# Kernel tuning notes

Hardware: AMD Instinct MI355X
Metric: run time of the kernel (lower is better)

The kernel has to match this reference:

```python
import jax, jax.numpy as jnp
from jax import lax

D_MODEL = 1024
BATCH = 4
SEQ = 4096
DEPTH = 2
DEC_BATCH = 16
DEC_SEQ = 16
PAST_LEN = 4096

CHUNK = 64
Q_BLOCK = 128
EPS = 1e-6
A_CHUNK = 128
A_GROUPS = 4
A_GROUP_DIM = 128
A_HALF = A_GROUPS * A_GROUP_DIM
B_HEADS = 8
B_KV_HEADS = 2
B_HEAD_DIM = 64
B_TOPK_MAX = 256
IDX_HEADS = 8
IDX_DIM = 32
C_HEADS = 8
C_HEAD_DIM = 64
N_BRANCH = 3
D_FF = ((8 * D_MODEL // 3 + 255) // 256) * 256
PLE_DIM = 256
IN_COLS = (2 * A_HALF + (B_HEADS + 2 * B_KV_HEADS) * B_HEAD_DIM + IDX_HEADS * IDX_DIM + IDX_DIM
           + IDX_HEADS + 3 * C_HEADS * C_HEAD_DIM + N_BRANCH * D_MODEL)


def rms_norm(x, g):
    xf = x.astype(jnp.float32)
    y = xf * lax.rsqrt(jnp.mean(xf * xf, axis=-1, keepdims=True) + EPS)
    return (y * g.astype(jnp.float32)).astype(x.dtype)


def split_columns(z):
    sizes = (A_HALF, A_HALF, B_HEADS * B_HEAD_DIM, B_KV_HEADS * B_HEAD_DIM, B_KV_HEADS * B_HEAD_DIM,
             IDX_HEADS * IDX_DIM, IDX_DIM, IDX_HEADS, C_HEADS * C_HEAD_DIM, C_HEADS * C_HEAD_DIM,
             C_HEADS * C_HEAD_DIM, N_BRANCH * D_MODEL)
    offs, acc = [], 0
    for s in sizes[:-1]:
        acc += s
        offs.append(acc)
    return jnp.split(z, offs, axis=-1)


def to_blocks(a):
    b, s = a.shape[:2]
    return a.reshape(b, s // Q_BLOCK, Q_BLOCK, *a.shape[2:]).swapaxes(0, 1)


def from_blocks(o):
    nb, b, qb = o.shape[:3]
    return o.swapaxes(0, 1).reshape(b, nb * qb, *o.shape[3:])


def gmlp_spatial(u, v, ws, bias):
    b, t, _ = v.shape
    nc = -(-t // A_CHUNK)
    vp = jnp.pad(v, ((0, 0), (0, nc * A_CHUNK - t), (0, 0)))
    vp = vp.reshape(b, nc, A_CHUNK, A_GROUPS, A_GROUP_DIM)
    i = jnp.arange(A_CHUNK)
    mask = (i[None, :] // CHUNK) <= (i[:, None] // CHUNK)
    wm = jnp.where(mask[None], ws, 0)
    mixed = jnp.einsum('gij,bcjgd->bcigd', wm, vp) + bias.T[None, None, :, :, None]
    mixed = mixed.reshape(b, nc * A_CHUNK, A_HALF)[:, :t]
    return u * mixed


def dsa_attend(q, qi, wi, q_pos, k, v, ki, k_pos, topk):
    f32 = jnp.float32
    b, nq = q.shape[:2]
    dots = jnp.einsum('bqhe,ble->bqhl', qi.astype(f32), ki.astype(f32)) * (IDX_DIM ** -0.5)
    score = jnp.einsum('bqhl,bqh->bql', jax.nn.relu(dots), wi.astype(f32))
    admissible = (k_pos[None, :] // CHUNK) <= (q_pos[:, None] // CHUNK)
    score = jnp.where(admissible[None], score, -jnp.inf)
    _, idx = lax.top_k(score, topk)
    valid = (k_pos[idx] // CHUNK) <= (q_pos // CHUNK)[None, :, None]
    gather = jax.vmap(lambda a, ix: a[ix])
    k_sel = gather(k, idx).astype(f32)
    v_sel = gather(v, idx).astype(f32)
    qg = q.reshape(b, nq, B_KV_HEADS, B_HEADS // B_KV_HEADS, B_HEAD_DIM).astype(f32)
    logits = jnp.einsum('bqhgd,bqnhd->bqhgn', qg, k_sel) * (B_HEAD_DIM ** -0.5)
    logits = jnp.where(valid[:, :, None, None, :], logits, -jnp.inf)
    probs = jax.nn.softmax(logits, axis=-1)
    o = jnp.einsum('bqhgn,bqnhd->bqhgd', probs, v_sel)
    return o.reshape(b, nq, B_HEADS * B_HEAD_DIM).astype(q.dtype)


def dsa_prompt(q, qi, wi, k, v, ki):
    s = q.shape[1]
    topk = min(B_TOPK_MAX, s // 4)
    pos = jnp.arange(s)

    def blk(args):
        qb, qib, wib, pb = args
        return dsa_attend(qb, qib, wib, pb, k, v, ki, pos, topk)

    out = lax.map(blk, (to_blocks(q), to_blocks(qi), to_blocks(wi), pos.reshape(s // Q_BLOCK, Q_BLOCK)))
    return from_blocks(out)


def stick_breaking(q, q_pos, k, v, k_pos):
    f32 = jnp.float32
    b, nq = q.shape[:2]
    z = jnp.einsum('bqhd,blhd->bhql', q.astype(f32), k.astype(f32)) * (C_HEAD_DIM ** -0.5)
    mask = k_pos[None, :] < q_pos[:, None]
    log_stay = jnp.where(mask, jax.nn.log_sigmoid(-z), 0.0)
    after = lax.cumsum(log_stay, axis=3, reverse=True) - log_stay
    w = jnp.where(mask, jnp.exp(jax.nn.log_sigmoid(z) + after), 0.0)
    o = jnp.einsum('bhql,blhd->bqhd', w, v.astype(f32))
    return o.reshape(b, nq, C_HEADS * C_HEAD_DIM).astype(q.dtype)


def stick_prompt(q, k, v):
    s = q.shape[1]
    pos = jnp.arange(s)

    def blk(args):
        qb, pb = args
        return stick_breaking(qb, pb, k, v, pos)

    out = lax.map(blk, (to_blocks(q), pos.reshape(s // Q_BLOCK, Q_BLOCK)))
    return from_blocks(out)


def mix_projections(x, prm):
    bsz, t, _ = x.shape
    h = rms_norm(x, prm['norm_mix'])
    au, av, bq, bk, bv, iq, ik, iw, cq, ck, cv, gl = split_columns(h @ prm['w_in'])
    au = jax.nn.gelu(au)
    av = rms_norm(jax.nn.gelu(av), prm['a_vnorm'])
    bq = rms_norm(bq.reshape(bsz, t, B_HEADS, B_HEAD_DIM), prm['b_qnorm'])
    bk = rms_norm(bk.reshape(bsz, t, B_KV_HEADS, B_HEAD_DIM), prm['b_knorm'])
    bv = bv.reshape(bsz, t, B_KV_HEADS, B_HEAD_DIM)
    iq = iq.reshape(bsz, t, IDX_HEADS, IDX_DIM)
    iw = iw * (IDX_HEADS ** -0.5)
    cq = cq.reshape(bsz, t, C_HEADS, C_HEAD_DIM)
    ck = ck.reshape(bsz, t, C_HEADS, C_HEAD_DIM)
    cv = cv.reshape(bsz, t, C_HEADS, C_HEAD_DIM)
    gates = jax.nn.sigmoid(gl + prm['gate_bias']).reshape(bsz, t, N_BRANCH, D_MODEL)
    return au, av, bq, bk, bv, iq, ik, iw, cq, ck, cv, gates


def run_layer(x, p, prm, past):
    au, av, bq, bk, bv, iq, ik, iw, cq, ck, cv, gates = mix_projections(x, prm)
    oa = gmlp_spatial(au, av, prm['a_ws'], prm['a_bias'])
    if past is None:
        ob = dsa_prompt(bq, iq, iw, bk, bv, ik)
        oc = stick_prompt(cq, ck, cv)
    else:
        pbk, pbv, pik, pck, pcv = past
        t = x.shape[1]
        n_past = pbk.shape[1]
        n_keys = n_past + t
        k_pos = jnp.arange(n_keys)
        q_pos = n_past + jnp.arange(t)
        ob = dsa_attend(bq, iq, iw, q_pos,
                        jnp.concatenate([pbk, bk], axis=1), jnp.concatenate([pbv, bv], axis=1),
                        jnp.concatenate([pik, ik], axis=1), k_pos, min(B_TOPK_MAX, n_keys // 4))
        oc = stick_breaking(cq, q_pos, jnp.concatenate([pck, ck], axis=1),
                            jnp.concatenate([pcv, cv], axis=1), k_pos)
    merged = (gates[:, :, 0] * (oa @ prm['w_br_a']) + gates[:, :, 1] * (ob @ prm['w_br_b'])
              + gates[:, :, 2] * (oc @ prm['w_br_c']))
    x = x + merged @ prm['w_out']
    hf = rms_norm(x, prm['norm_ffn'])
    g, up = jnp.split(hf @ prm['w_ffn_in'], 2, axis=-1)
    x = x + (jax.nn.silu(g) * up) @ prm['w_ffn_out']
    ple_gate = jax.nn.sigmoid(rms_norm(x, prm['norm_ple']) @ prm['w_ple_gate'])
    x = x + ple_gate * (p @ prm['w_ple_proj'])
    return x, (bk, bv, ik, ck, cv, av)


def stack_layers(states, i):
    return jnp.stack([s[i] for s in states])


def setup_inputs(seed: int = 0) -> dict:
    key = jax.random.key(seed)
    ks = jax.random.split(key, 32)

    def nrm(k, shape, scale=1.0):
        return jax.random.normal(k, shape, jnp.float32) * scale

    def gain(k, shape):
        return 1.0 + nrm(k, shape, 0.01)

    return {
        'x_prompt': nrm(ks[0], (BATCH, SEQ, D_MODEL)),
        'x_sample': nrm(ks[1], (DEC_BATCH, DEC_SEQ, D_MODEL)),
        'cache_b_k': nrm(ks[2], (DEPTH, DEC_BATCH, PAST_LEN, B_KV_HEADS, B_HEAD_DIM)),
        'cache_b_v': nrm(ks[3], (DEPTH, DEC_BATCH, PAST_LEN, B_KV_HEADS, B_HEAD_DIM)),
        'cache_b_kidx': nrm(ks[4], (DEPTH, DEC_BATCH, PAST_LEN, IDX_DIM)),
        'cache_c_k': nrm(ks[5], (DEPTH, DEC_BATCH, PAST_LEN, C_HEADS, C_HEAD_DIM)),
        'cache_c_v': nrm(ks[6], (DEPTH, DEC_BATCH, PAST_LEN, C_HEADS, C_HEAD_DIM)),
        'p_prompt': nrm(ks[7], (DEPTH, BATCH, SEQ, PLE_DIM)),
        'p_sample': nrm(ks[8], (DEPTH, DEC_BATCH, DEC_SEQ, PLE_DIM)),
        'norm_mix': gain(ks[9], (DEPTH, D_MODEL)),
        'w_in': nrm(ks[10], (DEPTH, D_MODEL, IN_COLS), D_MODEL ** -0.5),
        'gate_bias': nrm(ks[11], (DEPTH, N_BRANCH * D_MODEL), 0.01),
        'a_vnorm': gain(ks[12], (DEPTH, A_HALF)),
        'a_ws': nrm(ks[13], (DEPTH, A_GROUPS, A_CHUNK, A_CHUNK), A_CHUNK ** -0.5),
        'a_bias': 1.0 + nrm(ks[14], (DEPTH, A_GROUPS, A_CHUNK), 0.1),
        'b_qnorm': gain(ks[15], (DEPTH, B_HEAD_DIM)),
        'b_knorm': gain(ks[16], (DEPTH, B_HEAD_DIM)),
        'w_br_a': nrm(ks[17], (DEPTH, A_HALF, D_MODEL), A_HALF ** -0.5),
        'w_br_b': nrm(ks[18], (DEPTH, B_HEADS * B_HEAD_DIM, D_MODEL), (B_HEADS * B_HEAD_DIM) ** -0.5),
        'w_br_c': nrm(ks[19], (DEPTH, C_HEADS * C_HEAD_DIM, D_MODEL), (C_HEADS * C_HEAD_DIM) ** -0.5),
        'w_out': nrm(ks[20], (DEPTH, D_MODEL, D_MODEL), D_MODEL ** -0.5),
        'norm_ffn': gain(ks[21], (DEPTH, D_MODEL)),
        'w_ffn_in': nrm(ks[22], (DEPTH, D_MODEL, 2 * D_FF), D_MODEL ** -0.5),
        'w_ffn_out': nrm(ks[23], (DEPTH, D_FF, D_MODEL), D_FF ** -0.5),
        'norm_ple': gain(ks[24], (DEPTH, D_MODEL)),
        'w_ple_gate': nrm(ks[25], (DEPTH, D_MODEL, D_MODEL), D_MODEL ** -0.5),
        'w_ple_proj': nrm(ks[26], (DEPTH, PLE_DIM, D_MODEL), PLE_DIM ** -0.5),
    }


def reference(x_prompt, x_sample, cache_b_k, cache_b_v, cache_b_kidx, cache_c_k, cache_c_v,
              p_prompt, p_sample, norm_mix, w_in, gate_bias, a_vnorm, a_ws, a_bias, b_qnorm, b_knorm,
              w_br_a, w_br_b, w_br_c, w_out, norm_ffn, w_ffn_in, w_ffn_out, norm_ple, w_ple_gate,
              w_ple_proj):
    yp, ys = x_prompt, x_sample
    new_p, new_s = [], []
    for l in range(DEPTH):
        prm = {
            'norm_mix': norm_mix[l], 'w_in': w_in[l], 'gate_bias': gate_bias[l],
            'a_vnorm': a_vnorm[l], 'a_ws': a_ws[l], 'a_bias': a_bias[l],
            'b_qnorm': b_qnorm[l], 'b_knorm': b_knorm[l],
            'w_br_a': w_br_a[l], 'w_br_b': w_br_b[l], 'w_br_c': w_br_c[l], 'w_out': w_out[l],
            'norm_ffn': norm_ffn[l], 'w_ffn_in': w_ffn_in[l], 'w_ffn_out': w_ffn_out[l],
            'norm_ple': norm_ple[l], 'w_ple_gate': w_ple_gate[l], 'w_ple_proj': w_ple_proj[l],
        }
        yp, st_p = run_layer(yp, p_prompt[l], prm, None)
        ys, st_s = run_layer(ys, p_sample[l], prm,
                             (cache_b_k[l], cache_b_v[l], cache_b_kidx[l], cache_c_k[l], cache_c_v[l]))
        new_p.append(st_p)
        new_s.append(st_s)
    return (yp, ys,
            stack_layers(new_p, 0), stack_layers(new_p, 1), stack_layers(new_p, 2),
            stack_layers(new_p, 3), stack_layers(new_p, 4),
            stack_layers(new_s, 0), stack_layers(new_s, 1), stack_layers(new_s, 2),
            stack_layers(new_s, 3), stack_layers(new_s, 4), stack_layers(new_s, 5))
```

## Files before the change

### kernel.hip

```cpp
#include <hip/hip_runtime.h>
#include <hip/hip_cooperative_groups.h>
#include <stdint.h>
#include <cstdio>
namespace cg = cooperative_groups;

typedef unsigned short bf16_t;
typedef short bf16x8 __attribute__((ext_vector_type(8)));
typedef float f32x4 __attribute__((ext_vector_type(4)));
typedef unsigned u32x4 __attribute__((ext_vector_type(4)));
typedef unsigned u32x2 __attribute__((ext_vector_type(2)));
#define DEVI __device__ __forceinline__

constexpr int DM = 1024, NPR = 16384, NSM = 256, MT = NPR + NSM, SEQ = 4096, PAST = 4096;
constexpr int NIN = 6784, INSRC = 6696, DFF = 2816, NFFI = 5632;
constexpr float EPS = 1e-6f;
constexpr int O_YP = 0;
constexpr int O_YS = O_YP + NPR * DM;
constexpr int O_BKP = O_YS + NSM * DM;
constexpr int O_BVP = O_BKP + 2 * NPR * 128;
constexpr int O_IKP = O_BVP + 2 * NPR * 128;
constexpr int O_CKP = O_IKP + 2 * NPR * 32;
constexpr int O_CVP = O_CKP + 2 * NPR * 512;
constexpr int O_BKS = O_CVP + 2 * NPR * 512;
constexpr int O_BVS = O_BKS + 2 * NSM * 128;
constexpr int O_IKS = O_BVS + 2 * NSM * 128;
constexpr int O_CKS = O_IKS + 2 * NSM * 32;
constexpr int O_CVS = O_CKS + 2 * NSM * 512;
constexpr int O_AVS = O_CVS + 2 * NSM * 512;

constexpr int SMEM_HALF = 35328;
#define XCD_BAR_WORDS 3456

struct Params {
    const float *x_prompt, *x_sample, *cache_b_k, *cache_b_v, *cache_b_kidx, *cache_c_k, *cache_c_v, *p_prompt, *p_sample;
    const float *norm_mix, *w_in, *gate_bias, *a_vnorm, *a_ws, *a_bias, *b_qnorm, *b_knorm, *w_br_a, *w_br_b, *w_br_c, *w_out;
    const float *norm_ffn, *w_ffn_in, *w_ffn_out, *norm_ple, *w_ple_gate, *w_ple_proj;
    float* out;
    bf16_t *Win, *Wa, *Wb, *Wc, *Wout, *Wffi, *Wffo, *Wpg, *Wpp, *WS;
    float* X;
    bf16_t *H, *AU, *AVp, *BQ, *BK, *BV, *IQ, *IK;
    float* IW;
    bf16_t *CQ, *CK, *CV, *G, *OA, *OB, *OC, *MG, *ACT, *P;
    unsigned* bar;
};

typedef const __attribute__((address_space(4))) Params* CP;
DEVI CP launder(CP q) { asm volatile("" : "+s"(q)); return q; }

DEVI int tid_() { int t = __builtin_amdgcn_workitem_id_x(); asm volatile("" : "+v"(t)); return t; }
typedef float f32x2_t __attribute__((ext_vector_type(2)));
typedef __bf16 bf16x2_t __attribute__((ext_vector_type(2)));
DEVI unsigned pk_bf16(float lo, float hi) { const f32x2_t v = {lo, hi}; return __builtin_bit_cast(unsigned, __builtin_convertvector(v, bf16x2_t)); }
DEVI float bf_lo(unsigned u) { return __uint_as_float(u << 16); }
DEVI float bf_hi(unsigned u) { return __uint_as_float(u & 0xffff0000u); }
DEVI void st_bf4(bf16_t* dst, f32x4 v) { u32x2 w; w.x = pk_bf16(v[0], v[1]); w.y = pk_bf16(v[2], v[3]); *(u32x2*)dst = w; }
DEVI float sigmoidf_(float x) { return __builtin_amdgcn_rcpf(1.0f + __expf(-x)); }
DEVI float gelu_tanh(float x) { float u = 0.7978845608028654f * (x + 0.044715f * x * x * x); return x * sigmoidf_(2.0f * u); }
DEVI f32x4 mfma16(bf16x8 a, bf16x8 b, f32x4 c) { return __builtin_amdgcn_mfma_f32_16x16x32_bf16(a, b, c, 0, 0, 0); }
DEVI bf16x8 pack8(f32x4 a, f32x4 b) {
    u32x4 w; w.x = pk_bf16(a[0], a[1]); w.y = pk_bf16(a[2], a[3]); w.z = pk_bf16(b[0], b[1]); w.w = pk_bf16(b[2], b[3]);
    return __builtin_bit_cast(bf16x8, w);
}
DEVI bf16x8 zero8() { u32x4 w = {0u, 0u, 0u, 0u}; return __builtin_bit_cast(bf16x8, w); }
DEVI void wave_sync() {
    __builtin_amdgcn_fence(__ATOMIC_RELEASE, "wavefront");
    __builtin_amdgcn_wave_barrier();
    __builtin_amdgcn_fence(__ATOMIC_ACQUIRE, "wavefront");
}
template <int CTRL> DEVI float dppf(float v) { return __builtin_bit_cast(float, __builtin_amdgcn_update_dpp(0, __builtin_bit_cast(int, v), CTRL, 0xf, 0xf, true)); }
template <int CTRL> DEVI int dppi(int v) { return __builtin_amdgcn_update_dpp(0, v, CTRL, 0xf, 0xf, true); }
DEVI float wave_sum(float v) {
    v += dppf<0xB1>(v); v += dppf<0x4E>(v); v += dppf<0x141>(v); v += dppf<0x140>(v);
    v += __shfl_xor(v, 16); v += __shfl_xor(v, 32);
    return v;
}
DEVI float wave_max(float v) {
    v = fmaxf(v, dppf<0xB1>(v)); v = fmaxf(v, dppf<0x4E>(v)); v = fmaxf(v, dppf<0x141>(v)); v = fmaxf(v, dppf<0x140>(v));
    v = fmaxf(v, __shfl_xor(v, 16)); v = fmaxf(v, __shfl_xor(v, 32));
    return v;
}
DEVI int wave_sum_i(int v) {
    v += dppi<0xB1>(v); v += dppi<0x4E>(v); v += dppi<0x141>(v); v += dppi<0x140>(v);
    v += __shfl_xor(v, 16); v += __shfl_xor(v, 32);
    return v;
}
DEVI int wave_min_i(int v) {
#pragma unroll
    for (int o = 1; o < 64; o <<= 1) { const int t = __shfl_xor(v, o); v = t < v ? t : v; }
    return v;
}
DEVI float* state_out(float* out, int offP, int offS, int l, int row, int W) {
    return (row < NPR) ? out + offP + (size_t)(l * NPR + row) * W : out + offS + (size_t)(l * NSM + (row - NPR)) * W;
}

typedef __attribute__((address_space(3))) unsigned char* LdsP;
template <int NT>
DEVI void gemm_acc(f32x4 (&acc)[4][NT], const bf16_t* __restrict__ A, int lda, const bf16_t* __restrict__ Bt, int ldb, int K, unsigned char* smem0, unsigned char* smem1) {
    const int tid = tid_(), lane = tid & 63, wid = __builtin_amdgcn_readfirstlane(tid >> 6), wr = wid >> 1, wc = wid & 1, fr = lane & 15, fq = lane >> 4;
    LdsP lds0 = (LdsP)smem0;
    LdsP lds1 = (LdsP)smem1;
    constexpr int ABYTES = 128 * 128;
    const int csw = (lane & 7) ^ (((wid & 1) << 2) | (lane >> 4));
    const int rl = wid * 8 + (lane >> 3);
    const bf16_t* Ag = A + (size_t)rl * lda + csw * 8;
    const bf16_t* Bg = Bt + (size_t)rl * ldb + csw * 8;
    const int sw = fr >> 1;
    const int aoff = (wr * 64 + fr) * 128;
    const int boff = ABYTES + (wc * (NT * 16) + fr) * 128;
    const int nk = K >> 6;
    __syncthreads();
#define GEMM_ISSUE(kt_, L_) do { \
        _Pragma("unroll") for (int i_ = 0; i_ < 4; ++i_) \
            __builtin_amdgcn_global_load_lds((const unsigned*)(Ag + (size_t)(32 * i_) * lda + (kt_) * 64), (__attribute__((address_space(3))) unsigned*)((L_) + wid * 1024 + i_ * 4096), 16, 0, 0); \
        _Pragma("unroll") for (int i_ = 0; i_ < NT; ++i_) \
            __builtin_amdgcn_global_load_lds((const unsigned*)(Bg + (size_t)(32 * i_) * ldb + (kt_) * 64), (__attribute__((address_space(3))) unsigned*)((L_) + ABYTES + wid * 1024 + i_ * 4096), 16, 0, 0); \
    } while (0)
#define GEMM_COMPUTE(L_) do { \
        _Pragma("unroll") for (int ks = 0; ks < 2; ++ks) { \
            const int co = ((ks * 4 + fq) ^ sw) << 4; \
            bf16x8 af[4], bfr[NT]; \
            _Pragma("unroll") for (int m = 0; m < 4; ++m) af[m] = *(const __attribute__((address_space(3))) bf16x8*)((L_) + aoff + m * 2048 + co); \
            _Pragma("unroll") for (int n = 0; n < NT; ++n) bfr[n] = *(const __attribute__((address_space(3))) bf16x8*)((L_) + boff + n * 2048 + co); \
            __builtin_amdgcn_s_setprio(1); \
            _Pragma("unroll") for (int m = 0; m < 4; ++m) \
                _Pragma("unroll") for (int n = 0; n < NT; ++n) acc[m][n] = mfma16(bfr[n], af[m], acc[m][n]); \
            __builtin_amdgcn_s_setprio(0); \
        } } while (0)
    GEMM_ISSUE(0, lds0);
    for (int kt = 0; kt < nk; kt += 2) {
        asm volatile("s_waitcnt vmcnt(0)" ::: "memory");
        __syncthreads();
        GEMM_ISSUE(kt + 1, lds1);
        GEMM_COMPUTE(lds0);
        asm volatile("s_waitcnt vmcnt(0)" ::: "memory");
        __syncthreads();
        if (kt + 2 < nk) GEMM_ISSUE(kt + 2, lds0);
        GEMM_COMPUTE(lds1);
    }
#undef GEMM_ISSUE
#undef GEMM_COMPUTE
}
template <int NT>
DEVI void zero_acc(f32x4 (&acc)[4][NT]) {
#pragma unroll
    for (int m = 0; m < 4; ++m)
#pragma unroll
        for (int n = 0; n < NT; ++n) acc[m][n] = (f32x4){0.f, 0.f, 0.f, 0.f};
}

struct TileMap {
    int x, j, J, nct, rows, full, remr, total;
    DEVI void init(int nrt, int nct_) {
        const int G = gridDim.x;
        nct = nct_;
        if ((G & 7) == 0) { x = blockIdx.x & 7; j = blockIdx.x >> 3; J = G >> 3; rows = (nrt - x + 7) >> 3; }
        else { x = -1; j = blockIdx.x; J = G; rows = nrt; }
        full = rows >> 3; remr = rows & 7; total = rows * nct;
    }
    DEVI void get(int v, int& rt, int& ct) const {
        int g = v / (8 * nct), ri;
        if (g < full) { const int rem = v - g * 8 * nct; ct = rem >> 3; ri = rem & 7; }
        else { g = full; const int rem = v - full * 8 * nct; ct = rem / remr; ri = rem - ct * remr; }
        const int lr = g * 8 + ri;
        rt = (x >= 0) ? x + 8 * lr : lr;
    }
};
// ... 8 lines not shown
    const int tid = tid_();
    {
        const int kk = tid >> 4, n4 = (tid & 15) * 4;
        const int src = map_col(mode, tn * 64 + n4);
        f32x4 v[8];
#pragma unroll
        for (int ps = 0; ps < 8; ++ps) {
            v[ps] = (f32x4){0.f, 0.f, 0.f, 0.f};
            if (src >= 0) v[ps] = __builtin_nontemporal_load((const f32x4*)(W + (size_t)(tk * 128 + ps * 16 + kk) * Nsrc + src));
        }
#pragma unroll
        for (int ps = 0; ps < 8; ++ps) {
            const int k = ps * 16 + kk;
            tile[k * 65 + n4 + 0] = v[ps][0]; tile[k * 65 + n4 + 1] = v[ps][1]; tile[k * 65 + n4 + 2] = v[ps][2]; tile[k * 65 + n4 + 3] = v[ps][3];
        }
    }
    __syncthreads();
    {
        const int n = tid & 63, kc = (tid >> 6) * 32;
        bf16_t* dst = Bt + (size_t)(tn * 64 + n) * K + tk * 128 + kc;
#pragma unroll
        for (int q = 0; q < 4; ++q) {
            u32x4 w;
            w.x = pk_bf16(tile[(kc + q * 8 + 0) * 65 + n], tile[(kc + q * 8 + 1) * 65 + n]);
            w.y = pk_bf16(tile[(kc + q * 8 + 2) * 65 + n], tile[(kc + q * 8 + 3) * 65 + n]);
            w.z = pk_bf16(tile[(kc + q * 8 + 4) * 65 + n], tile[(kc + q * 8 + 5) * 65 + n]);
            w.w = pk_bf16(tile[(kc + q * 8 + 6) * 65 + n], tile[(kc + q * 8 + 7) * 65 + n]);
            *(u32x4*)(dst + q * 8) = w;
        }
    }
    __syncthreads();
}

DEVI void norm_phase(const float* __restrict__ srcP, const float* __restrict__ srcS, const float* __restrict__ gain, bf16_t* __restrict__ H, float* __restrict__ Xcopy) {
    const int lane = tid_() & 63;
    const int gw = blockIdx.x * 4 + (tid_() >> 6), nw = gridDim.x * 4;
    f32x4 g4[4];
#pragma unroll
    for (int i = 0; i < 4; ++i) g4[i] = *(const f32x4*)(gain + i * 256 + lane * 4);
    for (int r = gw; r < MT; r += nw) {
        const float* src = (r < NPR) ? srcP + (size_t)r * DM : srcS + (size_t)(r - NPR) * DM;
        f32x4 v[4];
        float ss = 0.f;
#pragma unroll
        for (int i = 0; i < 4; ++i) { v[i] = *(const f32x4*)(src + i * 256 + lane * 4); ss += v[i][0] * v[i][0] + v[i][1] * v[i][1] + v[i][2] * v[i][2] + v[i][3] * v[i][3]; }
        ss = wave_sum(ss);
        const float rstd = rsqrtf(ss * (1.0f / DM) + EPS);
#pragma unroll
        for (int i = 0; i < 4; ++i) {
            st_bf4(H + (size_t)r * DM + i * 256 + lane * 4, v[i] * rstd * g4[i]);
            if (Xcopy) *(f32x4*)(Xcopy + (size_t)r * DM + i * 256 + lane * 4) = v[i];
        }
    }
}

DEVI void phase0(CP p, unsigned char* smem) {
    float* tile = (float*)smem;
    {
        constexpr int T0 = 848, T1 = T0 + 704, T2 = T1 + 352, T3 = T2 + 128, T4 = T3 + 128, T5 = T4 + 64, T6 = T5 + 64, T7 = T6 + 64, T8 = T7 + 32;
        for (int u = blockIdx.x; u < 2 * T8; u += gridDim.x) {
            const int l = u / T8, r = u - l * T8;
            if (r < T0)      { const int t = r;      conv_tile(p->w_in + (size_t)l * DM * INSRC, INSRC, DM, p->Win + (size_t)l * NIN * DM, 1, t % 106, t / 106, tile); }
            else if (r < T1) { const int t = r - T0; conv_tile(p->w_ffn_in + (size_t)l * DM * NFFI, NFFI, DM, p->Wffi + (size_t)l * NFFI * DM, 2, t % 88, t / 88, tile); }
            else if (r < T2) { const int t = r - T1; conv_tile(p->w_ffn_out + (size_t)l * DFF * DM, DM, DFF, p->Wffo + (size_t)l * DM * DFF, 0, t % 16, t / 16, tile); }
            else if (r < T3) { const int t = r - T2; conv_tile(p->w_out + (size_t)l * DM * DM, DM, DM, p->Wout + (size_t)l * DM * DM, 0, t % 16, t / 16, tile); }
            else if (r < T4) { const int t = r - T3; conv_tile(p->w_ple_gate + (size_t)l * DM * DM, DM, DM, p->Wpg + (size_t)l * DM * DM, 0, t % 16, t / 16, tile); }
            else if (r < T5) { const int t = r - T4; conv_tile(p->w_br_a + (size_t)l * 512 * DM, DM, 512, p->Wa + (size_t)l * DM * 512, 0, t % 16, t / 16, tile); }
            else if (r < T6) { const int t = r - T5; conv_tile(p->w_br_b + (size_t)l * 512 * DM, DM, 512, p->Wb + (size_t)l * DM * 512, 0, t % 16, t / 16, tile); }
            else if (r < T7) { const int t = r - T6; conv_tile(p->w_br_c + (size_t)l * 512 * DM, DM, 512, p->Wc + (size_t)l * DM * 512, 0, t % 16, t / 16, tile); }
            else             { const int t = r - T7; conv_tile(p->w_ple_proj + (size_t)l * 256 * DM, DM, 256, p->Wpp + (size_t)l * DM * 256, 0, t % 16, t / 16, tile); }
        }
    }
    const int gt = blockIdx.x * 256 + tid_(), nt = gridDim.x * 256;
    for (int e = gt; e < 2 * 4 * 128 * 128; e += nt) {
        const int j = e & 127, i = (e >> 7) & 127;
        const float v = ((j >> 6) <= (i >> 6)) ? p->a_ws[e] : 0.f;
        p->WS[e] = (bf16_t)(pk_bf16(v, 0.f) & 0xffffu);
    }
    for (int e = gt; e < 2 * MT * 64; e += nt) {
        const int c4 = (e & 63) * 4, r = (e >> 6) % MT, l = (e >> 6) / MT;
        const float* src = (r < NPR) ? p->p_prompt + ((size_t)(l * NPR + r)) * 256 + c4 : p->p_sample + ((size_t)(l * NSM + r - NPR)) * 256 + c4;
        st_bf4(p->P + ((size_t)(l * MT + r)) * 256 + c4, __builtin_nontemporal_load((const f32x4*)src));
    }
    norm_phase(p->x_prompt, p->x_sample, p->norm_mix, p->H, p->X);
}

DEVI void phase_gemm_in(CP p, int l, unsigned char* smem, unsigned char* smem1) {
    const int tid = tid_(), lane = tid & 63, wid = tid >> 6, wr = wid >> 1, wc = wid & 1, fr = lane & 15, fq = lane >> 4;
    constexpr int NCT = NIN / 128;
    TileMap tm; tm.init(NPR / 128, NCT);
    const int nmain = (tm.total - tm.j + tm.J - 1) / tm.J;
    int extra = -1;
    if (tm.x >= 0) { const int j0 = tm.total % tm.J; if (tm.j >= j0) { const int k = (tm.j - j0) * 8 + tm.x; if (k < 2 * NCT) extra = k; } }
    else tm.init(MT / 128, NCT);
    const int nmain2 = (tm.total - tm.j + tm.J - 1) / tm.J;
    const int niter = (tm.x >= 0 ? nmain : nmain2) + (extra >= 0 ? 1 : 0);
    for (int it = 0; it < niter; ++it) {
        int ct, rt;
        if (extra < 0 || it + 1 < niter) tm.get(tm.j + it * tm.J, rt, ct);
        else { rt = NPR / 128 + extra / NCT; ct = extra % NCT; }
        f32x4 acc[4][4];
        zero_acc<4>(acc);
        gemm_acc<4>(acc, p->H + (size_t)rt * 128 * DM, DM, p->Win + ((size_t)l * NIN + ct * 128) * DM, DM, DM, smem, smem1);
        const int rbase = rt * 128 + wr * 64 + fr;
        const int cw = wc * 64 + fq * 4;
        if (ct < 8) {
            bf16_t* dst = (ct < 4) ? p->AU : p->AVp;
            const int cb = (ct & 3) * 128 + cw;
#pragma unroll
            for (int m = 0; m < 4; ++m)
#pragma unroll
                for (int n = 0; n < 4; ++n) {
                    f32x4 v = acc[m][n];
                    v[0] = gelu_tanh(v[0]); v[1] = gelu_tanh(v[1]); v[2] = gelu_tanh(v[2]); v[3] = gelu_tanh(v[3]);
                    st_bf4(dst + (size_t)(rbase + m * 16) * 512 + cb + n * 16, v);
                }
        } else if (ct < 13) {
            const float* gn = (ct < 12) ? p->b_qnorm + l * 64 : p->b_knorm + l * 64;
            f32x4 g4[4];
#pragma unroll
            for (int n = 0; n < 4; ++n) g4[n] = *(const f32x4*)(gn + n * 16 + fq * 4);
#pragma unroll
            for (int m = 0; m < 4; ++m) {
                float ss = 0.f;
#pragma unroll
                for (int n = 0; n < 4; ++n) { const f32x4 v = acc[m][n]; ss += v[0] * v[0] + v[1] * v[1] + v[2] * v[2] + v[3] * v[3]; }
                ss += __shfl_xor(ss, 16); ss += __shfl_xor(ss, 32);
                const float rstd = rsqrtf(ss * (1.0f / 64.0f) + EPS);
                const int row = rbase + m * 16;
#pragma unroll
                for (int n = 0; n < 4; ++n) {
                    const f32x4 v = acc[m][n] * rstd * g4[n];
                    if (ct < 12) st_bf4(p->BQ + (size_t)row * 512 + (ct - 8) * 128 + cw + n * 16, v);
                    else {
                        st_bf4(p->BK + (size_t)row * 128 + cw + n * 16, v);
                        __builtin_nontemporal_store(v, (f32x4*)(state_out(p->out, O_BKP, O_BKS, l, row, 128) + cw + n * 16));
                    }
                }
            }
        } else if (ct == 13) {
#pragma unroll
            for (int m = 0; m < 4; ++m)
#pragma unroll
                for (int n = 0; n < 4; ++n) {
                    const int row = rbase + m * 16;
                    st_bf4(p->BV + (size_t)row * 128 + cw + n * 16, acc[m][n]);
                    __builtin_nontemporal_store(acc[m][n], (f32x4*)(state_out(p->out, O_BVP, O_BVS, l, row, 128) + cw + n * 16));
                }
        } else if (ct < 16) {
#pragma unroll
            for (int m = 0; m < 4; ++m)
#pragma unroll
                for (int n = 0; n < 4; ++n) st_bf4(p->IQ + (size_t)(rbase + m * 16) * 256 + (ct - 14) * 128 + cw + n * 16, acc[m][n]);
        } else if (ct == 16) {
#pragma unroll
            for (int m = 0; m < 4; ++m)
#pragma unroll
                for (int n = 0; n < 4; ++n) {
                    const int row = rbase + m * 16, c = cw + n * 16;
                    if (c < 32) {
                        st_bf4(p->IK + (size_t)row * 32 + c, acc[m][n]);
                        __builtin_nontemporal_store(acc[m][n], (f32x4*)(state_out(p->out, O_IKP, O_IKS, l, row, 32) + c));
                    } else if (c < 40) {
                        *(f32x4*)(p->IW + (size_t)row * 8 + (c - 32)) = acc[m][n] * 0.35355339059327373f;
                    }
                }
        } else if (ct < 29) {
// ... 296 lines not shown
                }
            }
        }
    }
    wave_sync();
#pragma unroll
    for (int kh = 0; kh < 2; ++kh) {
        f32x4 x[4];
        f32x4 mx = (f32x4){-INFINITY, -INFINITY, -INFINITY, -INFINITY};
#pragma unroll
        for (int k = 0; k < 4; ++k) {
            const int n = lane + 64 * k;
            x[k] = (n < ngr * 16) ? *(const f32x4*)(wl + (kh * 256 + n) * 4) : (f32x4){-INFINITY, -INFINITY, -INFINITY, -INFINITY};
#pragma unroll
            for (int c = 0; c < 4; ++c) mx[c] = fmaxf(mx[c], x[k][c]);
        }
#pragma unroll
        for (int c = 0; c < 4; ++c) mx[c] = wave_max(mx[c]);
        f32x4 sm = (f32x4){0.f, 0.f, 0.f, 0.f};
#pragma unroll
        for (int k = 0; k < 4; ++k)
#pragma unroll
            for (int c = 0; c < 4; ++c) { x[k][c] = __expf(x[k][c] - mx[c]); sm[c] += x[k][c]; }
#pragma unroll
        for (int c = 0; c < 4; ++c) sm[c] = 1.0f / wave_sum(sm[c]);
#pragma unroll
        for (int k = 0; k < 4; ++k) {
            const int n = lane + 64 * k;
            if (n < ngr * 16) *(f32x4*)(wl + (kh * 256 + n) * 4) = x[k] * sm;
        }
    }
    wave_sync();
    const int kq = lane >> 3, dc = lane & 7;
#pragma unroll
    for (int kh = 0; kh < 2; ++kh) {
        float o[4][8];
#pragma unroll
        for (int hh = 0; hh < 4; ++hh)
#pragma unroll
            for (int e = 0; e < 8; ++e) o[hh][e] = 0.f;
        constexpr int KB = SAMPLE ? 4 : 8;
        constexpr int RW = SAMPLE ? 2 : 1;
        f32x4 ppC[KB], ppN[KB];
        u32x4 rwC[KB][RW], rwN[KB][RW];
#define PV_LOAD(n0_, PP_, RW_) do { \
        _Pragma("unroll") for (int j = 0; j < KB; ++j) { \
            const int n = (n0_) + 8 * j; \
            const bool ok = n < nsel; \
            const int kidx = ok ? idxl[n] : 0; \
            PP_[j] = ok ? *(const f32x4*)(wl + (kh * 256 + n) * 4) : (f32x4){0.f, 0.f, 0.f, 0.f}; \
            if (!SAMPLE) RW_[j][0] = *(const u32x4*)(p->BV + (size_t)(b * SEQ + kidx) * 128 + kh * 64 + dc * 8); \
            else { const float* s_ = kv_f32_ptr<SAMPLE>(p, p->cache_b_v, O_BVS, l, b, kidx, kh, dc * 8); \
                   RW_[j][0] = *(const u32x4*)s_; RW_[j][RW - 1] = *(const u32x4*)(s_ + 4); } \
        } } while (0)
        PV_LOAD(kq, ppC, rwC);
        for (int n0 = kq; n0 < nsel; n0 += 8 * KB) {
            if (n0 + 8 * KB < nsel) PV_LOAD(n0 + 8 * KB, ppN, rwN);
#pragma unroll
            for (int j = 0; j < KB; ++j) {
                float v[8];
                if (!SAMPLE) {
                    v[0] = bf_lo(rwC[j][0].x); v[1] = bf_hi(rwC[j][0].x); v[2] = bf_lo(rwC[j][0].y); v[3] = bf_hi(rwC[j][0].y);
                    v[4] = bf_lo(rwC[j][0].z); v[5] = bf_hi(rwC[j][0].z); v[6] = bf_lo(rwC[j][0].w); v[7] = bf_hi(rwC[j][0].w);
                } else {
                    v[0] = __uint_as_float(rwC[j][0].x); v[1] = __uint_as_float(rwC[j][0].y); v[2] = __uint_as_float(rwC[j][0].z); v[3] = __uint_as_float(rwC[j][0].w);
                    v[4] = __uint_as_float(rwC[j][RW - 1].x); v[5] = __uint_as_float(rwC[j][RW - 1].y); v[6] = __uint_as_float(rwC[j][RW - 1].z); v[7] = __uint_as_float(rwC[j][RW - 1].w);
                }
#pragma unroll
                for (int hh = 0; hh < 4; ++hh)
#pragma unroll
                    for (int e = 0; e < 8; ++e) o[hh][e] = fmaf(ppC[j][hh], v[e], o[hh][e]);
            }
#pragma unroll
            for (int j = 0; j < KB; ++j) { ppC[j] = ppN[j];
#pragma unroll
                for (int q = 0; q < RW; ++q) rwC[j][q] = rwN[j][q]; }
        }
#undef PV_LOAD
#pragma unroll
        for (int hh = 0; hh < 4; ++hh)
#pragma unroll
            for (int e = 0; e < 8; ++e) {
                float t = o[hh][e];
                t += dppf<0x128>(t); t += __shfl_xor(t, 16); t += __shfl_xor(t, 32);
                o[hh][e] = t;
            }
        if (kq == 0) {
#pragma unroll
            for (int hh = 0; hh < 4; ++hh) {
                u32x4 w;
                w.x = pk_bf16(o[hh][0], o[hh][1]); w.y = pk_bf16(o[hh][2], o[hh][3]); w.z = pk_bf16(o[hh][4], o[hh][5]); w.w = pk_bf16(o[hh][6], o[hh][7]);
                *(u32x4*)(p->OB + (size_t)qrow * 512 + (kh * 4 + hh) * 64 + dc * 8) = w;
            }
        }
    }
    wave_sync();
}

template <bool SAMPLE> DEVI void stick_unit(CP p, int l, int b, int h, int qt, unsigned char* smem) {
    bf16_t* Ks = (bf16_t*)smem;
    bf16_t* Vt = Ks + 64 * 72;
    bf16_t* Wl = Vt + 64 * 72;
    int* flags = (int*)(Wl + 4 * 16 * 72);
    const int tid = tid_(), lane = tid & 63, w = tid >> 6, fr = lane & 15, fq = lane >> 4;
    bf16_t* Ww = Wl + w * 16 * 72;
    int qrow_a, tbase, k0;
    if (!SAMPLE) { qrow_a = b * SEQ + qt * 64 + w * 16; tbase = qt * 64 + w * 16; k0 = qt * 64; }
    else { qrow_a = NPR + b * 16; tbase = PAST; k0 = PAST; }
    bf16x8 qf[2];
#pragma unroll
    for (int ks = 0; ks < 2; ++ks) qf[ks] = *(const bf16x8*)(p->CQ + (size_t)(qrow_a + fr) * 512 + h * 64 + ks * 32 + fq * 8);
    float R[4] = {0.f, 0.f, 0.f, 0.f};
    f32x4 O[4];
#pragma unroll
    for (int dt = 0; dt < 4; ++dt) O[dt] = (f32x4){0.f, 0.f, 0.f, 0.f};
    for (; k0 >= 0; k0 -= 64) {
        {
            const int key = tid >> 2, part = (tid & 3) * 16;
            u32x4 kr0, kr1, vr0, vr1;
            if (!SAMPLE) {
                const bf16_t* ks_ = p->CK + (size_t)(b * SEQ + k0 + key) * 512 + h * 64 + part;
                const bf16_t* vs_ = p->CV + (size_t)(b * SEQ + k0 + key) * 512 + h * 64 + part;
                kr0 = *(const u32x4*)ks_; kr1 = *(const u32x4*)(ks_ + 8);
                vr0 = *(const u32x4*)vs_; vr1 = *(const u32x4*)(vs_ + 8);
            } else {
                const int pos = k0 + key;
                const float *kp = nullptr, *vp = nullptr;
                if (pos < PAST) {
                    const size_t o = (((size_t)(l * 16 + b) * PAST + pos) * 8 + h) * 64 + part;
                    kp = p->cache_c_k + o; vp = p->cache_c_v + o;
                } else if (pos < PAST + 16) {
                    const size_t o = ((size_t)(l * NSM + b * 16 + pos - PAST) * 8 + h) * 64 + part;
                    kp = p->out + O_CKS + o; vp = p->out + O_CVS + o;
                }
                if (kp) {
                    const f32x4 a0 = *(const f32x4*)kp, a1 = *(const f32x4*)(kp + 4), a2 = *(const f32x4*)(kp + 8), a3 = *(const f32x4*)(kp + 12);
                    const f32x4 c0 = *(const f32x4*)vp, c1 = *(const f32x4*)(vp + 4), c2 = *(const f32x4*)(vp + 8), c3 = *(const f32x4*)(vp + 12);
                    kr0 = __builtin_bit_cast(u32x4, pack8(a0, a1)); kr1 = __builtin_bit_cast(u32x4, pack8(a2, a3));
                    vr0 = __builtin_bit_cast(u32x4, pack8(c0, c1)); vr1 = __builtin_bit_cast(u32x4, pack8(c2, c3));
                } else {
                    kr0 = kr1 = vr0 = vr1 = (u32x4){0u, 0u, 0u, 0u};
                }
            }
            *(u32x4*)(Ks + key * 72 + part) = kr0;
            *(u32x4*)(Ks + key * 72 + part + 8) = kr1;
#pragma unroll
            for (int c = 0; c < 4; ++c) {
                Vt[(part + 2 * c) * 72 + key] = (bf16_t)(vr0[c] & 0xffffu);
                Vt[(part + 2 * c + 1) * 72 + key] = (bf16_t)(vr0[c] >> 16);
                Vt[(part + 8 + 2 * c) * 72 + key] = (bf16_t)(vr1[c] & 0xffffu);
                Vt[(part + 8 + 2 * c + 1) * 72 + key] = (bf16_t)(vr1[c] >> 16);
            }
        }
        __syncthreads();
        float wv[4][4];
        float tot[4][4];
        float cs[4][4];
        float zz[4][4];
#pragma unroll
        for (int n = 0; n < 4; ++n) {
            f32x4 s = (f32x4){0.f, 0.f, 0.f, 0.f};
#pragma unroll
            for (int ks = 0; ks < 2; ++ks) {
                const bf16x8 kf = *(const bf16x8*)(Ks + (n * 16 + fr) * 72 + ks * 32 + fq * 8);
                s = mfma16(qf[ks], kf, s);
            }
            const int kpos = k0 + n * 16 + fr;
// ... 52 lines not shown
#pragma unroll
        for (int dt = 0; dt < 4; ++dt)
#pragma unroll
            for (int j = 0; j < 4; j += 2) {
                const unsigned pk = pk_bf16(O[dt][j], O[dt][j + 1]);
                p->OC[(size_t)(qrow_a + fq * 4 + j) * 512 + h * 64 + dt * 16 + fr] = (bf16_t)(pk & 0xffffu);
                p->OC[(size_t)(qrow_a + fq * 4 + j + 1) * 512 + h * 64 + dt * 16 + fr] = (bf16_t)(pk >> 16);
            }
    }
}

constexpr int NI_BS = NSM / 4, NI_BP = NPR / 4, NI_C = 2048 + 128, NI_A = 144 * 4;
constexpr int NI_TOTAL = NI_BS + NI_BP + NI_C + NI_A;
DEVI void phase_mixers(CP p, int l, unsigned char* smem, unsigned char* smem1, int* s_item) {
    const int tid = tid_();
    const int w = __builtin_amdgcn_readfirstlane(tid >> 6);
    unsigned char* wb = (w < 2) ? smem + w * 17664 : smem1 + (w - 2) * 17664;
    unsigned* wl = (unsigned*)wb;
    int* idxl = (int*)(wb + 16640);
    unsigned* ctr = p->bar + XCD_BAR_WORDS + 64 * l;
    if (tid == 0) *s_item = (int)__hip_atomic_fetch_add(ctr, 1u, __ATOMIC_RELAXED, __HIP_MEMORY_SCOPE_AGENT);
    __syncthreads();
    int item = __builtin_amdgcn_readfirstlane(*s_item);
    while (item < NI_TOTAL) {
        int nxt = 0;
        if (tid == 0) nxt = (int)__hip_atomic_fetch_add(ctr, 1u, __ATOMIC_RELAXED, __HIP_MEMORY_SCOPE_AGENT);
        if (item < NI_BS) {
            dsa_query<true>(p, l, NPR + item * 4 + w, wl, idxl);
        } else if (item < NI_BS + NI_BP) {
            const int k = item - NI_BS;
            const int bb = k >> 10, tt = 1023 - (k & 1023);
            dsa_query<false>(p, l, bb * SEQ + tt * 4 + w, wl, idxl);
        } else if (item < NI_BS + NI_BP + NI_C) {
            __syncthreads();
            const int u = item - NI_BS - NI_BP;
            if (u < 2048) { const int h = u & 7, qt = 63 - ((u >> 3) & 63), bb = u >> 9; stick_unit<false>(p, l, bb, h, qt, smem); }
            else { const int v = u - 2048; stick_unit<true>(p, l, v >> 3, v & 7, 0, smem); }
        } else {
            __syncthreads();
            const int u = item - NI_BS - NI_BP - NI_C;
            amix_unit(p, l, u >> 2, u & 3, smem);
        }
        __syncthreads();
        if (tid == 0) *s_item = nxt;
        __syncthreads();
        item = __builtin_amdgcn_readfirstlane(*s_item);
    }
}

template <int NT>
DEVI void phase_merge(CP p, int l, unsigned char* smem, unsigned char* smem1, int rt0, int nrt) {
    const int tid = tid_(), lane = tid & 63, wid = tid >> 6, wr = wid >> 1, wc = wid & 1, fr = lane & 15, fq = lane >> 4;
    constexpr int NCT = DM / (NT * 32);
    TileMap tm; tm.init(nrt, NCT);
    for (int v = tm.j; v < tm.total; v += tm.J) {
        int ct, rt; tm.get(v, rt, ct); rt += rt0;
        f32x4 mg[4][NT];
        zero_acc<NT>(mg);
        const int rbase = rt * 128 + wr * 64 + fr, cb = ct * (NT * 32) + wc * (NT * 16) + fq * 4;
#pragma unroll 1
        for (int br = 0; br < 3; ++br) {
            const bf16_t* A = (br == 0) ? p->OA : (br == 1) ? p->OB : p->OC;
            const bf16_t* W = ((br == 0) ? p->Wa : (br == 1) ? p->Wb : p->Wc) + (size_t)l * DM * 512;
            f32x4 acc[4][NT];
            zero_acc<NT>(acc);
            gemm_acc<NT>(acc, A + (size_t)rt * 128 * 512, 512, W + (size_t)ct * (NT * 32) * 512, 512, 512, smem, smem1);
#pragma unroll
            for (int m = 0; m < 4; ++m)
#pragma unroll
                for (int n = 0; n < NT; ++n) {
                    const u32x2 gg = *(const u32x2*)(p->G + (size_t)(rbase + m * 16) * 3072 + br * 1024 + cb + n * 16);
                    mg[m][n][0] += bf_lo(gg.x) * acc[m][n][0]; mg[m][n][1] += bf_hi(gg.x) * acc[m][n][1];
                    mg[m][n][2] += bf_lo(gg.y) * acc[m][n][2]; mg[m][n][3] += bf_hi(gg.y) * acc[m][n][3];
                }
        }
#pragma unroll
        for (int m = 0; m < 4; ++m)
#pragma unroll
            for (int n = 0; n < NT; ++n) st_bf4(p->MG + (size_t)(rbase + m * 16) * DM + cb + n * 16, mg[m][n]);
    }
}

template <int NT>
DEVI void phase_resid(CP p, const bf16_t* A, int K, const bf16_t* W, unsigned char* smem, unsigned char* smem1, int rt0, int nrt) {
    const int tid = tid_(), lane = tid & 63, wid = tid >> 6, wr = wid >> 1, wc = wid & 1, fr = lane & 15, fq = lane >> 4;
    constexpr int NCT = DM / (NT * 32);
    TileMap tm; tm.init(nrt, NCT);
    for (int v = tm.j; v < tm.total; v += tm.J) {
        int ct, rt; tm.get(v, rt, ct); rt += rt0;
        f32x4 acc[4][NT];
        zero_acc<NT>(acc);
        gemm_acc<NT>(acc, A + (size_t)rt * 128 * K, K, W + (size_t)ct * (NT * 32) * K, K, K, smem, smem1);
        const int rbase = rt * 128 + wr * 64 + fr, cb = ct * (NT * 32) + wc * (NT * 16) + fq * 4;
#pragma unroll
        for (int m = 0; m < 4; ++m)
#pragma unroll
            for (int n = 0; n < NT; ++n) {
                float* xp = p->X + (size_t)(rbase + m * 16) * DM + cb + n * 16;
                *(f32x4*)xp = *(const f32x4*)xp + acc[m][n];
            }
    }
}

DEVI void phase_ffn_in(CP p, int l, unsigned char* smem, unsigned char* smem1) {
    const int tid = tid_(), lane = tid & 63, wid = tid >> 6, wr = wid >> 1, wc = wid & 1, fr = lane & 15, fq = lane >> 4;
    constexpr int NCT = NFFI / 128, NRT = MT / 128;
    TileMap tm; tm.init(NRT, NCT);
    for (int v = tm.j; v < tm.total; v += tm.J) {
        int ct, rt; tm.get(v, rt, ct);
        f32x4 acc[4][4];
        zero_acc<4>(acc);
        gemm_acc<4>(acc, p->H + (size_t)rt * 128 * DM, DM, p->Wffi + ((size_t)l * NFFI + ct * 128) * DM, DM, DM, smem, smem1);
        const int rbase = rt * 128 + wr * 64 + fr, cb = ct * 64 + wc * 32 + fq * 4;
#pragma unroll
        for (int m = 0; m < 4; ++m)
#pragma unroll
            for (int n = 0; n < 2; ++n) {
                const f32x4 g = acc[m][n], up = acc[m][n + 2];
                f32x4 o;
#pragma unroll
                for (int j = 0; j < 4; ++j) o[j] = g[j] * sigmoidf_(g[j]) * up[j];
                st_bf4(p->ACT + (size_t)(rbase + m * 16) * DFF + cb + n * 16, o);
            }
    }
}

template <int NT>
DEVI void phase_ple(CP p, int l, unsigned char* smem, unsigned char* smem1, int rt0, int nrt) {
    const int tid = tid_(), lane = tid & 63, wid = tid >> 6, wr = wid >> 1, wc = wid & 1, fr = lane & 15, fq = lane >> 4;
    constexpr int NCT = DM / (NT * 32);
    TileMap tm; tm.init(nrt, NCT);
    for (int v = tm.j; v < tm.total; v += tm.J) {
        int ct, rt; tm.get(v, rt, ct); rt += rt0;
        f32x4 sg[4][NT];
        zero_acc<NT>(sg);
        gemm_acc<NT>(sg, p->H + (size_t)rt * 128 * DM, DM, p->Wpg + ((size_t)l * DM + ct * (NT * 32)) * DM, DM, DM, smem, smem1);
#pragma unroll
        for (int m = 0; m < 4; ++m)
#pragma unroll
            for (int n = 0; n < NT; ++n)
#pragma unroll
                for (int j = 0; j < 4; ++j) sg[m][n][j] = sigmoidf_(sg[m][n][j]);
        f32x4 acc[4][NT];
        zero_acc<NT>(acc);
        gemm_acc<NT>(acc, p->P + ((size_t)l * MT + rt * 128) * 256, 256, p->Wpp + ((size_t)l * DM + ct * (NT * 32)) * 256, 256, 256, smem, smem1);
        const int rbase = rt * 128 + wr * 64 + fr, cb = ct * (NT * 32) + wc * (NT * 16) + fq * 4;
#pragma unroll
        for (int m = 0; m < 4; ++m)
#pragma unroll
            for (int n = 0; n < NT; ++n) {
                const int row = rbase + m * 16;
                float* xp = p->X + (size_t)row * DM + cb + n * 16;
                const f32x4 r = *(const f32x4*)xp + sg[m][n] * acc[m][n];
                *(f32x4*)xp = r;
                if (l == 1) __builtin_nontemporal_store(r, (f32x4*)(p->out + (size_t)row * DM + cb + n * 16));
            }
    }
}

#define XB_TMO      128
#define XB_XCNT(j)  (256  + 64 * (j))
#define XB_XSUB(j)  (1280 + 64 * (j))
#define XB_XGEN(j)  (2304 + 64 * (j))
#define XB_TOP      3328
#define XB_TOPGEN   3392
#define XB_SPIN_CAP (1u << 18)
#define LAS __attribute__((address_space(3)))
DEVI unsigned xb_ld(unsigned* p) { return __hip_atomic_load(p, __ATOMIC_RELAXED, __HIP_MEMORY_SCOPE_AGENT); }
DEVI unsigned xb_add(unsigned* p, unsigned v) { return __hip_atomic_fetch_add(p, v, __ATOMIC_RELAXED, __HIP_MEMORY_SCOPE_AGENT); }
DEVI unsigned xb_xcc_id() { return (unsigned)__builtin_amdgcn_s_getreg((3 << 11) | 20) & 0xFu; }
#define XB_SPIN(cond, bar) do { unsigned _sp = 0; while (cond) { __builtin_amdgcn_s_sleep(1); \
    if ((++_sp & 255u) == 0u) { if (xb_ld(&(bar)[XB_TMO])) break; if (_sp > XB_SPIN_CAP) { atomicAdd(&(bar)[XB_TMO], 1u); break; } } } } while (0)
struct XcdBarrier { unsigned* bar; unsigned x; volatile LAS unsigned* st; };
DEVI XcdBarrier xcd_barrier_post(unsigned* bar, volatile LAS unsigned* st) {
    XcdBarrier b; b.bar = bar; b.x = xb_xcc_id(); b.st = st;
    if (__builtin_amdgcn_workitem_id_x() == 0) (void)xb_add(&bar[XB_XCNT(b.x)], 1u);
    return b;
}
DEVI void xcd_barrier_complete(unsigned* bar, unsigned x, unsigned& nloc, unsigned& nx) {
    const unsigned G = gridDim.x * gridDim.y * gridDim.z;
    unsigned sum, cnt, mine, sp = 0u;
    for (;;) {
        sum = 0u; cnt = 0u; mine = 0u;
#pragma unroll
        for (unsigned j = 0; j < 16; ++j) { const unsigned c = xb_ld(&bar[XB_XCNT(j)]); sum += c; cnt += (c > 0u) ? 1u : 0u; mine = (j == x) ? c : mine; }
        if (sum == G) break;
        __builtin_amdgcn_s_sleep(1);
        if ((++sp & 255u) == 0u) { if (xb_ld(&bar[XB_TMO])) break; if (sp > XB_SPIN_CAP) { atomicAdd(&bar[XB_TMO], 1u); break; } }
    }
    nloc = mine > 0u ? mine : 1u; nx = cnt > 0u ? cnt : 1u;
}
DEVI void xcd_barrier(const XcdBarrier& b) {
    asm volatile("s_waitcnt vmcnt(0)" ::: "memory");
    __syncthreads();
    if (__builtin_amdgcn_workitem_id_x() == 0) {
        unsigned* bar = b.bar;
        __builtin_amdgcn_s_waitcnt(0);
        unsigned nloc = b.st[0], nx = b.st[1];
        if (nloc == 0u) { xcd_barrier_complete(bar, b.x, nloc, nx); b.st[0] = nloc; b.st[1] = nx; }
        const unsigned old = xb_add(&bar[XB_XSUB(b.x)], 1u);
        const unsigned gen = old / nloc;
        if (old + 1u == (gen + 1u) * nloc) {
            __builtin_amdgcn_fence(__ATOMIC_RELEASE, "agent");
            asm volatile("s_waitcnt vmcnt(0)" ::: "memory");
            const unsigned og = xb_add(&bar[XB_TOP], 1u);
            const unsigned tg = og / nx;
            if (og + 1u == (tg + 1u) * nx) xb_add(&bar[XB_TOPGEN], 1u);
            else XB_SPIN(xb_ld(&bar[XB_TOPGEN]) == tg, bar);
            __builtin_amdgcn_fence(__ATOMIC_ACQUIRE, "agent");
            xb_add(&bar[XB_XGEN(b.x)], 1u);
            asm volatile("s_waitcnt vmcnt(0)" ::: "memory");
        } else {
            XB_SPIN(xb_ld(&bar[XB_XGEN(b.x)]) == gen, bar);
            __builtin_amdgcn_fence(__ATOMIC_ACQUIRE, "agent");
            asm volatile("s_waitcnt vmcnt(0)" ::: "memory");
        }
    }
    __syncthreads();
}

__global__ void __launch_bounds__(256, 2) mega(Params p_by_value) {
    cg::grid_group grid = cg::this_grid();
    __shared__ __attribute__((aligned(16))) unsigned char smem[SMEM_HALF];
    __shared__ __attribute__((aligned(16))) unsigned char smem1[SMEM_HALF];
    __shared__ uint4 xb_words;
    __shared__ int s_item[4];
    if (__builtin_amdgcn_workitem_id_x() == 0) xb_words = make_uint4(0u, 0u, 0u, 0u);
    __syncthreads();
    CP p = (CP)__builtin_amdgcn_kernarg_segment_ptr();
    if (launder(p)->out == nullptr) grid.sync();
    XcdBarrier xb = xcd_barrier_post(launder(p)->bar, (volatile LAS unsigned*)&xb_words);
    phase0(launder(p), smem);
    xcd_barrier(xb);
    for (int l = 0; l < 2; ++l) {
        if (l > 0) { CP q = launder(p); norm_phase(q->X, q->X + (size_t)NPR * DM, q->norm_mix + l * DM, q->H, nullptr); xcd_barrier(xb); }
        phase_gemm_in(launder(p), l, smem, smem1);
        xcd_barrier(xb);
        phase_mixers(launder(p), l, smem, smem1, s_item);
        xcd_barrier(xb);
        phase_merge<4>(launder(p), l, smem, smem1, 0, 128);
        phase_merge<1>(launder(p), l, smem, smem1, 128, 2);
        xcd_barrier(xb);
        { CP q = launder(p); phase_resid<4>(q, q->MG, DM, q->Wout + (size_t)l * DM * DM, smem, smem1, 0, 128); }
        { CP q = launder(p); phase_resid<1>(q, q->MG, DM, q->Wout + (size_t)l * DM * DM, smem, smem1, 128, 2); }
        xcd_barrier(xb);
        { CP q = launder(p); norm_phase(q->X, q->X + (size_t)NPR * DM, q->norm_ffn + l * DM, q->H, nullptr); }
        xcd_barrier(xb);
        phase_ffn_in(launder(p), l, smem, smem1);
        xcd_barrier(xb);
        { CP q = launder(p); phase_resid<4>(q, q->ACT, DFF, q->Wffo + (size_t)l * DM * DFF, smem, smem1, 0, 128); }
        { CP q = launder(p); phase_resid<1>(q, q->ACT, DFF, q->Wffo + (size_t)l * DM * DFF, smem, smem1, 128, 2); }
        xcd_barrier(xb);
        { CP q = launder(p); norm_phase(q->X, q->X + (size_t)NPR * DM, q->norm_ple + l * DM, q->H, nullptr); }
        xcd_barrier(xb);
        phase_ple<4>(launder(p), l, smem, smem1, 0, 128);
        phase_ple<1>(launder(p), l, smem, smem1, 128, 2);
        if (l == 0) xcd_barrier(xb);
    }
}

extern "C" void kernel_launch(void* const* d_in, const int* in_sizes, int n_in, void* d_out, int out_size, void* d_ws, size_t ws_size, hipStream_t stream) {
    static int grid_blocks = 0;
    if (!grid_blocks) {
        int dev = 0, cus = 0, per_cu = 0;
        hipGetDevice(&dev);
        hipDeviceGetAttribute(&cus, hipDeviceAttributeMultiprocessorCount, dev);
        hipOccupancyMaxActiveBlocksPerMultiprocessor(&per_cu, mega, 256, 0);
        if (per_cu > 2) per_cu = 2;
        if (per_cu < 1) per_cu = 1;
        grid_blocks = cus * per_cu;
    }
    Params hp{};
    const float** fin = (const float**)&hp;
    for (int i = 0; i < 27; ++i) fin[i] = (const float*)d_in[i];
    hp.out = (float*)d_out;
    unsigned char* ws = (unsigned char*)d_ws;
    size_t off = 0;
    auto take = [&](size_t bytes) { void* r = ws + off; off += (bytes + 255) & ~(size_t)255; return r; };
    hp.Win = (bf16_t*)take((size_t)2 * NIN * DM * 2);
    hp.Wa = (bf16_t*)take((size_t)2 * DM * 512 * 2);
    hp.Wb = (bf16_t*)take((size_t)2 * DM * 512 * 2);
    hp.Wc = (bf16_t*)take((size_t)2 * DM * 512 * 2);
    hp.Wout = (bf16_t*)take((size_t)2 * DM * DM * 2);
    hp.Wffi = (bf16_t*)take((size_t)2 * NFFI * DM * 2);
    hp.Wffo = (bf16_t*)take((size_t)2 * DM * DFF * 2);
    hp.Wpg = (bf16_t*)take((size_t)2 * DM * DM * 2);
    hp.Wpp = (bf16_t*)take((size_t)2 * DM * 256 * 2);
    hp.WS = (bf16_t*)take((size_t)2 * 4 * 128 * 128 * 2);
    hp.X = (float*)take((size_t)MT * DM * 4);
    hp.H = (bf16_t*)take((size_t)MT * DM * 2);
    hp.AU = (bf16_t*)take((size_t)MT * 512 * 2);
    hp.AVp = (bf16_t*)take((size_t)MT * 512 * 2);
    hp.BQ = (bf16_t*)take((size_t)MT * 512 * 2);
    hp.BK = (bf16_t*)take((size_t)MT * 128 * 2);
    hp.BV = (bf16_t*)take((size_t)MT * 128 * 2);
    hp.IQ = (bf16_t*)take((size_t)MT * 256 * 2);
    hp.IK = (bf16_t*)take((size_t)MT * 32 * 2);
    hp.IW = (float*)take((size_t)MT * 8 * 4);
    hp.CQ = (bf16_t*)take((size_t)MT * 512 * 2);
    hp.CK = (bf16_t*)take((size_t)MT * 512 * 2);
    hp.CV = (bf16_t*)take((size_t)MT * 512 * 2);
    hp.G = (bf16_t*)take((size_t)MT * 3072 * 2);
    hp.OA = (bf16_t*)take((size_t)MT * 512 * 2);
    hp.OB = (bf16_t*)take((size_t)MT * 512 * 2);
    hp.OC = (bf16_t*)take((size_t)MT * 512 * 2);
    hp.MG = (bf16_t*)take((size_t)MT * DM * 2);
    hp.ACT = (bf16_t*)take((size_t)MT * DFF * 2);
    hp.P = (bf16_t*)take((size_t)2 * MT * 256 * 2);
    hp.bar = (unsigned*)take((size_t)(XCD_BAR_WORDS + 256) * 4);
    hipMemsetAsync(hp.bar, 0, (size_t)(XCD_BAR_WORDS + 256) * 4, stream);
    void* args[] = {&hp};
    hipError_t e = hipLaunchCooperativeKernel((void*)mega, dim3(grid_blocks), dim3(256), args, 0, stream);
    if (e != hipSuccess) fprintf(stderr, "cooperative launch failed: %s (grid %d)\n", hipGetErrorString(e), grid_blocks);
}
```

Measured before the change: 3.242 ms.

## Read layer-0 residual base from inputs and use shuffle-only wave reductions

The first norm phase no longer copies x_prompt/x_sample into the fp32 residual buffer X. The layer-0 output-projection residual now reads its base directly from the input tensors and writes X, which removes one full write pass and a later re-read of X. Separately, the DPP-based wave reductions are replaced by plain __shfl_xor loops, which are likely slower because ds_swizzle/bpermute costs more than DPP. This mixes a memory-traffic saving with what looks like a regression or simplification in the reductions.

```diff
diff --git a/kernel.hip b/kernel.hip
--- a/kernel.hip
+++ b/kernel.hip
@@ -67,21 +67,19 @@
     __builtin_amdgcn_wave_barrier();
     __builtin_amdgcn_fence(__ATOMIC_ACQUIRE, "wavefront");
 }
-template <int CTRL> DEVI float dppf(float v) { return __builtin_bit_cast(float, __builtin_amdgcn_update_dpp(0, __builtin_bit_cast(int, v), CTRL, 0xf, 0xf, true)); }
-template <int CTRL> DEVI int dppi(int v) { return __builtin_amdgcn_update_dpp(0, v, CTRL, 0xf, 0xf, true); }
 DEVI float wave_sum(float v) {
-    v += dppf<0xB1>(v); v += dppf<0x4E>(v); v += dppf<0x141>(v); v += dppf<0x140>(v);
-    v += __shfl_xor(v, 16); v += __shfl_xor(v, 32);
+#pragma unroll
+    for (int o = 1; o < 64; o <<= 1) v += __shfl_xor(v, o);
     return v;
 }
 DEVI float wave_max(float v) {
-    v = fmaxf(v, dppf<0xB1>(v)); v = fmaxf(v, dppf<0x4E>(v)); v = fmaxf(v, dppf<0x141>(v)); v = fmaxf(v, dppf<0x140>(v));
-    v = fmaxf(v, __shfl_xor(v, 16)); v = fmaxf(v, __shfl_xor(v, 32));
+#pragma unroll
+    for (int o = 1; o < 64; o <<= 1) v = fmaxf(v, __shfl_xor(v, o));
     return v;
 }
 DEVI int wave_sum_i(int v) {
-    v += dppi<0xB1>(v); v += dppi<0x4E>(v); v += dppi<0x141>(v); v += dppi<0x140>(v);
-    v += __shfl_xor(v, 16); v += __shfl_xor(v, 32);
+#pragma unroll
+    for (int o = 1; o < 64; o <<= 1) v += __shfl_xor(v, o);
     return v;
 }
 DEVI int wave_min_i(int v) {
@@ -256,7 +254,7 @@
         const float* src = (r < NPR) ? p->p_prompt + ((size_t)(l * NPR + r)) * 256 + c4 : p->p_sample + ((size_t)(l * NSM + r - NPR)) * 256 + c4;
         st_bf4(p->P + ((size_t)(l * MT + r)) * 256 + c4, __builtin_nontemporal_load((const f32x4*)src));
     }
-    norm_phase(p->x_prompt, p->x_sample, p->norm_mix, p->H, p->X);
+    norm_phase(p->x_prompt, p->x_sample, p->norm_mix, p->H, nullptr);
 }
 
 DEVI void phase_gemm_in(CP p, int l, unsigned char* smem, unsigned char* smem1) {
@@ -719,7 +717,7 @@
 #pragma unroll
             for (int e = 0; e < 8; ++e) {
                 float t = o[hh][e];
-                t += dppf<0x128>(t); t += __shfl_xor(t, 16); t += __shfl_xor(t, 32);
+                t += __shfl_xor(t, 8); t += __shfl_xor(t, 16); t += __shfl_xor(t, 32);
                 o[hh][e] = t;
             }
         if (kq == 0) {
@@ -938,7 +936,7 @@
 }
 
 template <int NT>
-DEVI void phase_resid(CP p, const bf16_t* A, int K, const bf16_t* W, unsigned char* smem, unsigned char* smem1, int rt0, int nrt) {
+DEVI void phase_resid(CP p, const bf16_t* A, int K, const bf16_t* W, bool from_inputs, unsigned char* smem, unsigned char* smem1, int rt0, int nrt) {
     const int tid = tid_(), lane = tid & 63, wid = tid >> 6, wr = wid >> 1, wc = wid & 1, fr = lane & 15, fq = lane >> 4;
     constexpr int NCT = DM / (NT * 32);
     TileMap tm; tm.init(nrt, NCT);
@@ -952,8 +950,10 @@
         for (int m = 0; m < 4; ++m)
 #pragma unroll
             for (int n = 0; n < NT; ++n) {
-                float* xp = p->X + (size_t)(rbase + m * 16) * DM + cb + n * 16;
-                *(f32x4*)xp = *(const f32x4*)xp + acc[m][n];
+                const int row = rbase + m * 16;
+                float* xp = p->X + (size_t)row * DM + cb + n * 16;
+                const float* bp = !from_inputs ? xp : (row < NPR ? p->x_prompt + (size_t)row * DM : p->x_sample + (size_t)(row - NPR) * DM) + cb + n * 16;
+                *(f32x4*)xp = *(const f32x4*)bp + acc[m][n];
             }
     }
 }
@@ -1097,15 +1097,15 @@
         phase_merge<4>(launder(p), l, smem, smem1, 0, 128);
         phase_merge<1>(launder(p), l, smem, smem1, 128, 2);
         xcd_barrier(xb);
-        { CP q = launder(p); phase_resid<4>(q, q->MG, DM, q->Wout + (size_t)l * DM * DM, smem, smem1, 0, 128); }
-        { CP q = launder(p); phase_resid<1>(q, q->MG, DM, q->Wout + (size_t)l * DM * DM, smem, smem1, 128, 2); }
+        { CP q = launder(p); phase_resid<4>(q, q->MG, DM, q->Wout + (size_t)l * DM * DM, l == 0, smem, smem1, 0, 128); }
+        { CP q = launder(p); phase_resid<1>(q, q->MG, DM, q->Wout + (size_t)l * DM * DM, l == 0, smem, smem1, 128, 2); }
         xcd_barrier(xb);
         { CP q = launder(p); norm_phase(q->X, q->X + (size_t)NPR * DM, q->norm_ffn + l * DM, q->H, nullptr); }
         xcd_barrier(xb);
         phase_ffn_in(launder(p), l, smem, smem1);
         xcd_barrier(xb);
-        { CP q = launder(p); phase_resid<4>(q, q->ACT, DFF, q->Wffo + (size_t)l * DM * DFF, smem, smem1, 0, 128); }
-        { CP q = launder(p); phase_resid<1>(q, q->ACT, DFF, q->Wffo + (size_t)l * DM * DFF, smem, smem1, 128, 2); }
+        { CP q = launder(p); phase_resid<4>(q, q->ACT, DFF, q->Wffo + (size_t)l * DM * DFF, false, smem, smem1, 0, 128); }
+        { CP q = launder(p); phase_resid<1>(q, q->ACT, DFF, q->Wffo + (size_t)l * DM * DFF, false, smem, smem1, 128, 2); }
         xcd_barrier(xb);
         { CP q = launder(p); norm_phase(q->X, q->X + (size_t)NPR * DM, q->norm_ple + l * DM, q->H, nullptr); }
         xcd_barrier(xb);
```

Result: no change. 3.209 ms (-1.0%).
